# Performance work log

Hardware: AMD Instinct MI355X
Metric: run time of the kernel (lower is better)

Reference implementation:

```python
"""Hybrid bidirectional encoder block: parallel differential-attention and multi-head-latent-attention branches with per-channel sigmoid-gated merge, followed by a dense SwiGLU FFN.

Inputs:  x_prompt (BATCH, SEQ, D_MODEL), x_sample (DEC_BATCH, DEC_SEQ, D_MODEL), plus weights stacked on a leading DEPTH axis.
Outputs: (y_prompt (BATCH, SEQ, D_MODEL), y_sample (DEC_BATCH, DEC_SEQ, D_MODEL)), both computed with the same parameter arrays.
"""
import math
import jax, jax.numpy as jnp
from jax import lax
import numpy as np

D_MODEL = 2048
BATCH = 1
SEQ = 8192
DEPTH = 1
DEC_BATCH = 1
DEC_SEQ = 16384

DA_HEADS = 8
DA_QK_DIM = 64
DA_V_DIM = 2 * DA_QK_DIM
DA_ROT_DIM = DA_QK_DIM // 4
MLA_HEADS = 8
MLA_Q_RANK = 512
MLA_KV_RANK = 512
MLA_NOPE_DIM = 128
MLA_ROPE_DIM = 64
MLA_V_DIM = 128
ROPE_THETA = 500000.0
Q_BLOCK = 128
NORM_EPS = 1e-6
FFN_HIDDEN = -(-8 * D_MODEL // (3 * 256)) * 256
DA_Q_COLS = DA_HEADS * 2 * DA_QK_DIM
DA_K_COLS = DA_HEADS * 2 * DA_QK_DIM
DA_V_COLS = DA_HEADS * DA_V_DIM
GATE_COLS = 2 * D_MODEL
IN_COLS = DA_Q_COLS + DA_K_COLS + DA_V_COLS + MLA_Q_RANK + MLA_KV_RANK + MLA_ROPE_DIM + GATE_COLS
DA_OUT = DA_HEADS * DA_V_DIM
MLA_OUT = MLA_HEADS * MLA_V_DIM


def rmsnorm(x, g):
    xf = x.astype(jnp.float32)
    y = xf * lax.rsqrt(jnp.mean(xf * xf, axis=-1, keepdims=True) + NORM_EPS)
    return (y * g.astype(jnp.float32)).astype(x.dtype)


def rope(x, rot_dim):
    """Rotary (rotate-half) on the first rot_dim dims of the last axis; x is (B, S, ..., d)."""
    s = x.shape[1]
    pos = jnp.arange(s, dtype=jnp.float32)
    inv_freq = ROPE_THETA ** (-jnp.arange(0, rot_dim, 2, dtype=jnp.float32) / rot_dim)
    ang = pos[:, None] * inv_freq[None, :]
    ang = ang.reshape((s,) + (1,) * (x.ndim - 3) + (rot_dim // 2,))
    cos, sin = jnp.cos(ang), jnp.sin(ang)
    xr = x[..., :rot_dim].astype(jnp.float32)
    x1, x2 = xr[..., : rot_dim // 2], xr[..., rot_dim // 2:]
    rot = jnp.concatenate([x1 * cos - x2 * sin, x2 * cos + x1 * sin], axis=-1).astype(x.dtype)
    return jnp.concatenate([rot, x[..., rot_dim:]], axis=-1)


def to_blocks(t):
    """(B, S, ...) -> (S // Q_BLOCK, B, Q_BLOCK, ...)."""
    b, s = t.shape[:2]
    return jnp.moveaxis(t.reshape((b, s // Q_BLOCK, Q_BLOCK) + t.shape[2:]), 1, 0)


def from_blocks(t):
    """(nb, B, Q_BLOCK, ...) -> (B, S, ...)."""
    t = jnp.moveaxis(t, 0, 1)
    return t.reshape((t.shape[0], t.shape[1] * t.shape[2]) + t.shape[3:])


def softmax_f32(s, scale):
    return jax.nn.softmax(s.astype(jnp.float32) * scale, axis=-1)


def diff_attention(q, k, v, lam, subln_g, lambda_init):
    """q, k: (B, S, H, 2, DA_QK_DIM); v: (B, S, H, DA_V_DIM) -> (B, S, H*DA_V_DIM)."""
    b, s = q.shape[:2]
    scale = DA_QK_DIM ** -0.5
    k1, k2 = k[..., 0, :], k[..., 1, :]

    def block(qb):
        a1 = softmax_f32(jnp.einsum('bqhd,bkhd->bhqk', qb[..., 0, :], k1), scale)
        a2 = softmax_f32(jnp.einsum('bqhd,bkhd->bhqk', qb[..., 1, :], k2), scale)
        a = (a1 - lam * a2).astype(v.dtype)
        return jnp.einsum('bhqk,bkhd->bqhd', a, v)

    o = from_blocks(lax.map(block, to_blocks(q)))
    o = rmsnorm(o, subln_g) * (1.0 - lambda_init)
    return o.reshape(b, s, DA_OUT)


def mla_attention(c_q, c_kv, k_rope, q_norm_g, w_q_b, kv_norm_g, w_kv_b):
    """Latent attention: c_q (B,S,Q_RANK), c_kv (B,S,KV_RANK), k_rope (B,S,ROPE_DIM) -> (B,S,H*V)."""
    b, s = c_q.shape[:2]
    q = (rmsnorm(c_q, q_norm_g) @ w_q_b).reshape(b, s, MLA_HEADS, MLA_NOPE_DIM + MLA_ROPE_DIM)
    q_nope, q_rope = q[..., :MLA_NOPE_DIM], rope(q[..., MLA_NOPE_DIM:], MLA_ROPE_DIM)
    kv = (rmsnorm(c_kv, kv_norm_g) @ w_kv_b).reshape(b, s, MLA_HEADS, MLA_NOPE_DIM + MLA_V_DIM)
    k_nope, v = kv[..., :MLA_NOPE_DIM], kv[..., MLA_NOPE_DIM:]
    k_r = rope(k_rope[:, :, None, :], MLA_ROPE_DIM)[:, :, 0, :]
    scale = (MLA_NOPE_DIM + MLA_ROPE_DIM) ** -0.5

    def block(qs):
        qn, qr = qs
        sc = jnp.einsum('bqhd,bkhd->bhqk', qn, k_nope) + jnp.einsum('bqhd,bkd->bhqk', qr, k_r)
        p = softmax_f32(sc, scale).astype(v.dtype)
        return jnp.einsum('bhqk,bkhd->bqhd', p, v)

    o = from_blocks(lax.map(block, (to_blocks(q_nope), to_blocks(q_rope))))
    return o.reshape(b, s, MLA_OUT)


def encoder_layer(x, lambda_init, attn_norm_g, w_in, da_lambda_q1, da_lambda_k1, da_lambda_q2,
                  da_lambda_k2, da_subln_g, mla_q_norm_g, mla_w_q_b, mla_kv_norm_g, mla_w_kv_b,
                  w_branch_da, w_branch_mla, w_out, ffn_norm_g, w_gate, w_up, w_down):
    b, s, _ = x.shape
    h = rmsnorm(x, attn_norm_g)
    proj = h @ w_in
    cuts = np.cumsum([DA_Q_COLS, DA_K_COLS, DA_V_COLS, MLA_Q_RANK, MLA_KV_RANK, MLA_ROPE_DIM]).tolist()
    q_da, k_da, v_da, c_q, c_kv, k_rope, gate_logits = jnp.split(proj, cuts, axis=-1)
    q_da = rope(q_da.reshape(b, s, DA_HEADS, 2, DA_QK_DIM), DA_ROT_DIM)
    k_da = rope(k_da.reshape(b, s, DA_HEADS, 2, DA_QK_DIM), DA_ROT_DIM)
    v_da = v_da.reshape(b, s, DA_HEADS, DA_V_DIM)
    lam = (jnp.exp(jnp.sum(da_lambda_q1.astype(jnp.float32) * da_lambda_k1.astype(jnp.float32)))
           - jnp.exp(jnp.sum(da_lambda_q2.astype(jnp.float32) * da_lambda_k2.astype(jnp.float32)))
           + lambda_init)
    o_da = diff_attention(q_da, k_da, v_da, lam, da_subln_g, lambda_init)
    o_mla = mla_attention(c_q, c_kv, k_rope, mla_q_norm_g, mla_w_q_b, mla_kv_norm_g, mla_w_kv_b)
    gates = jax.nn.sigmoid(gate_logits.astype(jnp.float32)).astype(x.dtype)
    g_da, g_mla = gates[..., :D_MODEL], gates[..., D_MODEL:]
    merged = g_da * (o_da @ w_branch_da) + g_mla * (o_mla @ w_branch_mla)
    x = x + merged @ w_out
    h = rmsnorm(x, ffn_norm_g)
    x = x + (jax.nn.silu(h @ w_gate) * (h @ w_up)) @ w_down
    return x


def trunk(x, attn_norm_g, w_in, da_lambda_q1, da_lambda_k1, da_lambda_q2, da_lambda_k2, da_subln_g,
          mla_q_norm_g, mla_w_q_b, mla_kv_norm_g, mla_w_kv_b, w_branch_da, w_branch_mla, w_out,
          ffn_norm_g, w_gate, w_up, w_down, final_norm_g):
    for l in range(DEPTH):
        lambda_init = 0.8 - 0.6 * math.exp(-0.3 * l)
        x = encoder_layer(x, lambda_init, attn_norm_g[l], w_in[l], da_lambda_q1[l], da_lambda_k1[l],
                          da_lambda_q2[l], da_lambda_k2[l], da_subln_g[l], mla_q_norm_g[l], mla_w_q_b[l],
                          mla_kv_norm_g[l], mla_w_kv_b[l], w_branch_da[l], w_branch_mla[l], w_out[l],
                          ffn_norm_g[l], w_gate[l], w_up[l], w_down[l])
    return rmsnorm(x, final_norm_g)


def setup_inputs(seed: int = 0) -> dict:
    key = jax.random.key(seed)
    ks = jax.random.split(key, 24)

    def w(k, shape, fan_in):
        return jax.random.normal(k, shape, jnp.float32) * fan_in ** -0.5

    def gain(k, shape):
        return 1.0 + 0.02 * jax.random.normal(k, shape, jnp.float32)

    def lam(k):
        return 0.1 * jax.random.normal(k, (DEPTH, DA_QK_DIM), jnp.float32)

    return {
        "x_prompt": jax.random.normal(ks[0], (BATCH, SEQ, D_MODEL), jnp.float32),
        "x_sample": jax.random.normal(ks[1], (DEC_BATCH, DEC_SEQ, D_MODEL), jnp.float32),
        "attn_norm_g": gain(ks[2], (DEPTH, D_MODEL)),
        "w_in": w(ks[3], (DEPTH, D_MODEL, IN_COLS), D_MODEL),
        "da_lambda_q1": lam(ks[4]),
        "da_lambda_k1": lam(ks[5]),
        "da_lambda_q2": lam(ks[6]),
        "da_lambda_k2": lam(ks[7]),
        "da_subln_g": gain(ks[8], (DEPTH, DA_V_DIM)),
        "mla_q_norm_g": gain(ks[9], (DEPTH, MLA_Q_RANK)),
        "mla_w_q_b": w(ks[10], (DEPTH, MLA_Q_RANK, MLA_HEADS * (MLA_NOPE_DIM + MLA_ROPE_DIM)), MLA_Q_RANK),
        "mla_kv_norm_g": gain(ks[11], (DEPTH, MLA_KV_RANK)),
        "mla_w_kv_b": w(ks[12], (DEPTH, MLA_KV_RANK, MLA_HEADS * (MLA_NOPE_DIM + MLA_V_DIM)), MLA_KV_RANK),
        "w_branch_da": w(ks[13], (DEPTH, DA_OUT, D_MODEL), DA_OUT),
        "w_branch_mla": w(ks[14], (DEPTH, MLA_OUT, D_MODEL), MLA_OUT),
        "w_out": w(ks[15], (DEPTH, D_MODEL, D_MODEL), D_MODEL),
        "ffn_norm_g": gain(ks[16], (DEPTH, D_MODEL)),
        "w_gate": w(ks[17], (DEPTH, D_MODEL, FFN_HIDDEN), D_MODEL),
        "w_up": w(ks[18], (DEPTH, D_MODEL, FFN_HIDDEN), D_MODEL),
        "w_down": w(ks[19], (DEPTH, FFN_HIDDEN, D_MODEL), FFN_HIDDEN),
        "final_norm_g": gain(ks[20], (D_MODEL,)),
    }


def reference(x_prompt, x_sample, attn_norm_g, w_in, da_lambda_q1, da_lambda_k1, da_lambda_q2,
              da_lambda_k2, da_subln_g, mla_q_norm_g, mla_w_q_b, mla_kv_norm_g, mla_w_kv_b,
              w_branch_da, w_branch_mla, w_out, ffn_norm_g, w_gate, w_up, w_down, final_norm_g):
    params = (attn_norm_g, w_in, da_lambda_q1, da_lambda_k1, da_lambda_q2, da_lambda_k2, da_subln_g,
              mla_q_norm_g, mla_w_q_b, mla_kv_norm_g, mla_w_kv_b, w_branch_da, w_branch_mla, w_out,
              ffn_norm_g, w_gate, w_up, w_down, final_norm_g)
    y_prompt = trunk(x_prompt, *params)
    y_sample = trunk(x_sample, *params)
    return (y_prompt, y_sample)
```

## Files before the change

### kernel.hip

```cpp
#include <hip/hip_runtime.h>
#include <hip/hip_cooperative_groups.h>
#include <cstdio>
#include <cstdint>
namespace cg = cooperative_groups;

#define LAS __attribute__((address_space(3)))
typedef unsigned short bf16_t;
typedef short bf16x8 __attribute__((ext_vector_type(8)));
typedef short s16x4 __attribute__((ext_vector_type(4)));
typedef float f32x4 __attribute__((ext_vector_type(4)));
typedef float f32x16 __attribute__((ext_vector_type(16)));
typedef unsigned u32x4 __attribute__((ext_vector_type(4)));
typedef unsigned u32x2 __attribute__((ext_vector_type(2)));

constexpr int DM = 2048, S0 = 8192, S1 = 16384, T = S0 + S1;
constexpr int FF = 5632;
constexpr float EPS = 1e-6f;
constexpr float LOG2E = 1.4426950408889634f;

constexpr size_t MiB = 1u << 20;
constexpr size_t WS_SSQ = 0;
constexpr size_t WS_BAR = 2 * MiB;
constexpr size_t WS_RSTD = 2 * MiB + 256 * 1024;
constexpr size_t WS_TDA = 3 * MiB;
// ... 347 lines not shown
#pragma unroll
            for (int m = 0; m < 4; ++m) {
                const int row = row0 + ai * 128 + m * 16;
                const float* xr = row < S0 ? x0 + (size_t)row * DM : x1 + (size_t)(row - S0) * DM;
#pragma unroll
                for (int bj = 0; bj < 2; ++bj) {
                    const int col = pn * 256 + bj * 128 + cl;
                    const f32x4 a0 = *(const f32x4*)(xr + col) + acc[ai][bj][m][0], a1 = *(const f32x4*)(xr + col + 4) + acc[ai][bj][m][1];
                    *(u32x4*)(XB + (size_t)row * DM + col) = pack8(a0, a1);
                }
            }
    }
};
struct EpiX2 {
    static constexpr bool PERM = true;
    bf16_t* XB;
    __device__ __forceinline__ void operator()(AccRef acc, const pg8::Unit& u, int wr, int wc, int fr, int fq) const {
        const int pn = u.pn, row0 = u.pm * 256 + wr * 64 + fr, cl = wc * 32 + 8 * fq;
#pragma unroll
        for (int ai = 0; ai < 2; ++ai)
#pragma unroll
            for (int m = 0; m < 4; ++m) {
                const int row = row0 + ai * 128 + m * 16;
#pragma unroll
                for (int bj = 0; bj < 2; ++bj) {
                    const size_t off = (size_t)row * DM + pn * 256 + bj * 128 + cl;
                    f32x4 m0, m1; unpack8(*(const u32x4*)(XB + off), m0, m1);
                    *(u32x4*)(XB + off) = pack8(m0 + acc[ai][bj][m][0], m1 + acc[ai][bj][m][1]);
                }
            }
    }
};
struct EpiSwiGLU {
    static constexpr bool PERM = true;
    bf16_t* ACT; const float* rstd;
    __device__ __forceinline__ void operator()(AccRef acc, const pg8::Unit& u, int wr, int wc, int fr, int fq) const {
        const int pn = u.pn, row0 = u.pm * 256 + wr * 64 + fr, cl = wc * 32 + 8 * fq;
#pragma unroll
        for (int ai = 0; ai < 2; ++ai)
#pragma unroll
            for (int m = 0; m < 4; ++m) {
                const int row = row0 + ai * 128 + m * 16;
                const float rs = rstd[row];
                f32x4 a[2];
#pragma unroll
                for (int n = 0; n < 2; ++n) { const f32x4 gt = acc[ai][0][m][n] * rs, up = acc[ai][1][m][n] * rs;
#pragma unroll
                    for (int e = 0; e < 4; ++e) a[n][e] = gt[e] * sigmoidf_(gt[e]) * up[e]; }
                *(u32x4*)(ACT + (size_t)row * FF + pn * 128 + cl) = pack8(a[0], a[1]);
            }
    }
};

namespace att {
constexpr int KVBLK = 64, SHM_V = 16384, SHM_K = 16384, SHM_KR = 8192;
#define KSWZ(row, colB) ((row) * 256 + ((colB) ^ (((row) & 15) << 4)))
#define KRSWZ(row, colB) ((row) * 128 + ((colB) ^ ((((row) >> 1) & 7) << 4)))
#define SBAR() __builtin_amdgcn_sched_barrier(0)
__device__ __forceinline__ int crow(int r, int hi) { return (r & 3) + 8 * (r >> 2) + 4 * hi; }
template <int MODE> struct Cst { static constexpr float SCALE = MODE ? 0.07216878364870322f : 0.125f; static constexpr float C = SCALE * LOG2E; static constexpr float THRS = 8.0f / SCALE; };

template <int MODE> __device__ __forceinline__ void partialSM(f32x16& p0, f32x16& p1, float& m_reg, float& mn, float& alpha) {
    constexpr float C = Cst<MODE>::C;
    float pmax = p0[0];
#pragma unroll
    for (int r = 1; r < 16; ++r) pmax = fmaxf(pmax, p0[r]);
#pragma unroll
    for (int r = 0; r < 16; ++r) pmax = fmaxf(pmax, p1[r]);
    { auto rr = __builtin_amdgcn_permlane32_swap(__float_as_uint(pmax), __float_as_uint(pmax), false, false);
      pmax = fmaxf(__uint_as_float(rr[0]), __uint_as_float(rr[1])); }
    if (__builtin_expect(__all(pmax - m_reg <= Cst<MODE>::THRS), 1)) { mn = m_reg; alpha = 1.f; }
    else { mn = fmaxf(m_reg, pmax); alpha = __builtin_amdgcn_exp2f((m_reg - mn) * C); m_reg = mn; }
    const float mnC = -mn * C;
#pragma unroll
    for (int r = 0; r < 16; ++r) p0[r] = fmaf(p0[r], C, mnC);
#pragma unroll
    for (int r = 0; r < 16; ++r) p1[r] = fmaf(p1[r], C, mnC);
#pragma unroll
    for (int r = 0; r < 16; ++r) p0[r] = __builtin_amdgcn_exp2f(p0[r]);
}
__device__ __forceinline__ void finishSM(f32x16& p0, f32x16& p1, float alpha, float& l_reg, bf16x8& pa0, bf16x8& pa1, bf16x8& pa2, bf16x8& pa3) {
#pragma unroll
    for (int r = 0; r < 16; ++r) p1[r] = __builtin_amdgcn_exp2f(p1[r]);
    float ps = 0;
#pragma unroll
    for (int r = 0; r < 16; ++r) ps += p0[r];
#pragma unroll
    for (int r = 0; r < 16; ++r) ps += p1[r];
    { auto rr = __builtin_amdgcn_permlane32_swap(__float_as_uint(ps), __float_as_uint(ps), false, false);
      ps = __uint_as_float(rr[0]) + __uint_as_float(rr[1]); }
    l_reg = l_reg * alpha + ps;
#define PK4(P, BASE, OUT) do { unsigned a0 = cvt_pk_bf16(P[BASE + 0], P[BASE + 1]), a1 = cvt_pk_bf16(P[BASE + 2], P[BASE + 3]);   \
    unsigned b0 = cvt_pk_bf16(P[BASE + 4], P[BASE + 5]), b1 = cvt_pk_bf16(P[BASE + 6], P[BASE + 7]);                              \
    auto r0 = __builtin_amdgcn_permlane32_swap(a0, b0, false, false); auto r1 = __builtin_amdgcn_permlane32_swap(a1, b1, false, false); \
    u32x4 w = {r0[0], r1[0], r0[1], r1[1]}; OUT = *reinterpret_cast<bf16x8*>(&w); } while (0)
    PK4(p0, 0, pa0); PK4(p0, 8, pa1); PK4(p1, 0, pa2); PK4(p1, 8, pa3);
#undef PK4
}
template <int MODE> __device__ __forceinline__ void qkt(f32x16& p0, f32x16& p1, const LAS unsigned char* Kt, const LAS unsigned char* Krt, const bf16x8* qr, int r32, int hi, int comp) {
    p0 = f32x16{}; p1 = f32x16{};
    constexpr int NDN = MODE ? 8 : 4;
#pragma unroll
    for (int d0 = 0; d0 < NDN; ++d0) { const int cb = ((MODE ? 0 : comp * 64) + d0 * 16 + hi * 8) * 2;
        const bf16x8 b0 = *(const LAS bf16x8*)(Kt + KSWZ(r32, cb));
        const bf16x8 b1 = *(const LAS bf16x8*)(Kt + KSWZ(32 + r32, cb));
        p0 = __builtin_amdgcn_mfma_f32_32x32x16_bf16(b0, qr[d0], p0, 0, 0, 0);
        p1 = __builtin_amdgcn_mfma_f32_32x32x16_bf16(b1, qr[d0], p1, 0, 0, 0); }
    if constexpr (MODE == 1) {
#pragma unroll
        for (int d0 = 0; d0 < 4; ++d0) { const int cb = (d0 * 16 + hi * 8) * 2;
            const bf16x8 b0 = *(const LAS bf16x8*)(Krt + KRSWZ(r32, cb));
            const bf16x8 b1 = *(const LAS bf16x8*)(Krt + KRSWZ(32 + r32, cb));
            p0 = __builtin_amdgcn_mfma_f32_32x32x16_bf16(b0, qr[8 + d0], p0, 0, 0, 0);
            p1 = __builtin_amdgcn_mfma_f32_32x32x16_bf16(b1, qr[8 + d0], p1, 0, 0, 0); }
    }
}
__device__ __forceinline__ int v_st(int k, int c) { const int kk = (k & ~0xC) | ((k & 4) << 1) | ((k & 8) >> 1); return ((kk >> 3) * 4 + (c >> 5)) * 512 + ((kk & 7) * 32 + (c & 31)) * 2; }
__device__ __forceinline__ int v_rd_base(int lane) { return ((lane & 3) << 3) | (((lane >> 2) & 3) << 6) | (((lane >> 4) & 1) << 5) | (((lane >> 5) & 1) << 8); }
constexpr int v_rd_off(int d0, int ks, int half) { return d0 * 512 + ks * 4096 + half * 2048; }
template <int OFF> __device__ __forceinline__ s16x4 tr_read(int vb) {
    s16x4 r; asm volatile("ds_read_b64_tr_b16 %0, %1 offset:%2" : "=&v"(r) : "v"(vb), "i"(OFF) : "memory"); return r;
}
template <int D0> __device__ __forceinline__ void pv_one(f32x16& od, int vb, bf16x8 pa0, bf16x8 pa1, bf16x8 pa2, bf16x8 pa3) {
    const s16x4 l0 = tr_read<v_rd_off(D0, 0, 0)>(vb), h0 = tr_read<v_rd_off(D0, 0, 1)>(vb), l1 = tr_read<v_rd_off(D0, 1, 0)>(vb), h1 = tr_read<v_rd_off(D0, 1, 1)>(vb);
    const s16x4 l2 = tr_read<v_rd_off(D0, 2, 0)>(vb), h2 = tr_read<v_rd_off(D0, 2, 1)>(vb), l3 = tr_read<v_rd_off(D0, 3, 0)>(vb), h3 = tr_read<v_rd_off(D0, 3, 1)>(vb);
    asm volatile("s_waitcnt lgkmcnt(0)" ::: "memory"); SBAR();
#define PK(L, H) (bf16x8){L[0], L[1], L[2], L[3], H[0], H[1], H[2], H[3]}
    od = __builtin_amdgcn_mfma_f32_32x32x16_bf16(pa0, PK(l0, h0), od, 0, 0, 0);
    od = __builtin_amdgcn_mfma_f32_32x32x16_bf16(pa1, PK(l1, h1), od, 0, 0, 0);
    od = __builtin_amdgcn_mfma_f32_32x32x16_bf16(pa2, PK(l2, h2), od, 0, 0, 0);
    od = __builtin_amdgcn_mfma_f32_32x32x16_bf16(pa3, PK(l3, h3), od, 0, 0, 0);
#undef PK
}
__device__ __forceinline__ void pv_d0(f32x16* o, int vb, bf16x8 pa0, bf16x8 pa1, bf16x8 pa2, bf16x8 pa3) {
    pv_one<0>(o[0], vb, pa0, pa1, pa2, pa3); pv_one<1>(o[1], vb, pa0, pa1, pa2, pa3); pv_one<2>(o[2], vb, pa0, pa1, pa2, pa3); pv_one<3>(o[3], vb, pa0, pa1, pa2, pa3);
}
__device__ __forceinline__ bf16_t f2bf(float f) { return (bf16_t)(cvt_pk_bf16(f, f) & 0xffffu); }

template <int MODE>
__device__ __forceinline__ void attn_unit(LAS unsigned char* lds, const bf16_t* Qb, const bf16_t* __restrict__ Kh, const bf16_t* __restrict__ Krh, const bf16_t* __restrict__ Vh,
                                          int seq, bf16_t* Ob, float lam, const float* __restrict__ subg, int wv) {
    constexpr int ND = MODE ? 12 : 4, LDQ = MODE ? 1536 : 3072, LDK = MODE ? 2048 : 3072, LDO = MODE ? 1024 : 3072, SD = MODE ? 1 : 2;
    constexpr int OFF_V = 0, OFF_K = 2 * SHM_V, OFF_KR = OFF_K + 2 * SHM_K, OFF_WS = MODE ? OFF_KR + 2 * SHM_KR : OFF_KR;
    int tid = wv * 64 + lane_id(); asm volatile("" : "+v"(tid));
    const int wid = __builtin_amdgcn_readfirstlane(tid >> 6), lane = tid & 63, r32 = lane & 31, hi = lane >> 5;
    const int comp = MODE ? 0 : (wid >> 2), wq = MODE ? wid : (wid & 3);
    LAS float* wsf = (LAS float*)(lds + OFF_WS) + wid * 64; LAS float* li_l = wsf; LAS float* al_l = wsf + 32;
    float m_reg = -1e30f, l_reg = 0; f32x16 o[4] = {}; bf16x8 qr[ND];
    const bf16_t* Qw = Qb + (size_t)(wq * 32 + r32) * LDQ + comp * 64 + hi * 8;
#pragma unroll
    for (int d0 = 0; d0 < ND; ++d0) qr[d0] = *(const bf16x8*)(Qw + d0 * 16);
    const int sr = tid >> 4, sc = (tid & 15) * 8, vst0 = v_st(sr, sc), vst1 = v_st(32 + sr, sc);
    const int krr = tid >> 3, krc = (tid & 7) * 8;
    const int vb0 = (int)(unsigned)(uintptr_t)(lds + OFF_V) + v_rd_base(lane);
    struct Slot { bf16x8 vs0, vs1, ks0, ks1, kr; } sl[SD];
#define SLOAD(i, k0) do { sl[i].vs0 = *(const bf16x8*)(Vh + (size_t)((k0) + sr) * LDK + sc); sl[i].vs1 = *(const bf16x8*)(Vh + (size_t)((k0) + 32 + sr) * LDK + sc); \
    sl[i].ks0 = *(const bf16x8*)(Kh + (size_t)((k0) + sr) * LDK + sc); sl[i].ks1 = *(const bf16x8*)(Kh + (size_t)((k0) + 32 + sr) * LDK + sc); \
    if constexpr (MODE == 1) sl[i].kr = *(const bf16x8*)(Krh + (size_t)((k0) + krr) * 64 + krc); } while (0)
#define SWRITE(b, i) do { *(LAS bf16x8*)(lds + OFF_V + (b) * SHM_V + vst0) = sl[i].vs0; *(LAS bf16x8*)(lds + OFF_V + (b) * SHM_V + vst1) = sl[i].vs1; \
    *(LAS bf16x8*)(lds + OFF_K + (b) * SHM_K + KSWZ(sr, sc * 2)) = sl[i].ks0; *(LAS bf16x8*)(lds + OFF_K + (b) * SHM_K + KSWZ(32 + sr, sc * 2)) = sl[i].ks1; \
    if constexpr (MODE == 1) *(LAS bf16x8*)(lds + OFF_KR + (b) * SHM_KR + KRSWZ(krr, krc * 2)) = sl[i].kr; } while (0)
#define SWAIT() do { if constexpr (SD == 2) asm volatile("s_waitcnt vmcnt(4)" ::: "memory"); else asm volatile("s_waitcnt vmcnt(0)" ::: "memory"); } while (0)
#define RESC(a) do { if (__any((a) < 1.f)) { if (hi == 0) al_l[r32] = (a); asm volatile("s_waitcnt lgkmcnt(0)" ::: "memory"); \
    _Pragma("unroll") for (int d = 0; d < 4; ++d) _Pragma("unroll") for (int r = 0; r < 16; ++r) o[d][r] *= al_l[crow(r, hi)]; } } while (0)
#define KB(b) (lds + OFF_K + (b) * SHM_K)
#define KRB(b) (lds + OFF_KR + (b) * SHM_KR)
    f32x16 pA0, pA1, pB0, pB1; float mnA, mnB, alA, alB; bf16x8 pa0, pa1, pa2, pa3; const int NT = seq / KVBLK;
    constexpr int SE = 0, SO = SD - 1;
    SLOAD(SE, 0); asm volatile("s_waitcnt vmcnt(0)" ::: "memory"); SWRITE(0, SE); __syncthreads();
    qkt<MODE>(pA0, pA1, KB(0), KRB(0), qr, r32, hi, comp); partialSM<MODE>(pA0, pA1, m_reg, mnA, alA);
    SLOAD(SO, KVBLK); if constexpr (SD == 2) { if (2 < NT) SLOAD(SE, 2 * KVBLK); }
    SWAIT(); SWRITE(1, SO); __syncthreads();
    for (int j = 1; j + 1 < NT; j += 2) {
        SBAR(); qkt<MODE>(pB0, pB1, KB(1), KRB(1), qr, r32, hi, comp);
        finishSM(pA0, pA1, alA, l_reg, pa0, pa1, pa2, pa3); SBAR();
        SLOAD(SO, (j + SD) * KVBLK); SBAR();
        pv_d0(o, vb0, pa0, pa1, pa2, pa3); partialSM<MODE>(pB0, pB1, m_reg, mnB, alB);
        __syncthreads(); SWAIT(); SWRITE(0, SE);
        RESC(alB); __syncthreads();
        SBAR(); qkt<MODE>(pA0, pA1, KB(0), KRB(0), qr, r32, hi, comp);
        finishSM(pB0, pB1, alB, l_reg, pa0, pa1, pa2, pa3); SBAR();
        if (SD == 1 || j + 3 < NT) SLOAD(SE, (j + 1 + SD) * KVBLK); SBAR();
        pv_d0(o, vb0 + SHM_V, pa0, pa1, pa2, pa3); partialSM<MODE>(pA0, pA1, m_reg, mnA, alA);
        __syncthreads(); SWAIT(); SWRITE(1, SO);
        RESC(alA); __syncthreads();
    }
    SBAR(); qkt<MODE>(pB0, pB1, KB(1), KRB(1), qr, r32, hi, comp);
    finishSM(pA0, pA1, alA, l_reg, pa0, pa1, pa2, pa3); SBAR();
    pv_d0(o, vb0, pa0, pa1, pa2, pa3); partialSM<MODE>(pB0, pB1, m_reg, mnB, alB);
    __syncthreads(); RESC(alB);
    finishSM(pB0, pB1, alB, l_reg, pa0, pa1, pa2, pa3); SBAR();
    pv_d0(o, vb0 + SHM_V, pa0, pa1, pa2, pa3);
    if (hi == 0) li_l[r32] = l_reg; asm volatile("s_waitcnt lgkmcnt(0)" ::: "memory");
    float rli[16];
#pragma unroll
    for (int r = 0; r < 16; ++r) rli[r] = __builtin_amdgcn_rcpf(li_l[crow(r, hi)]);
    if constexpr (MODE == 1) {
        bf16_t* Ow = Ob + (size_t)(wq * 32) * LDO;
#pragma unroll
        for (int r = 0; r < 16; ++r) { const int orow = crow(r, hi);
#pragma unroll
            for (int d0 = 0; d0 < 4; ++d0) Ow[(size_t)orow * LDO + d0 * 32 + r32] = f2bf(o[d0][r] * rli[r]); }
        __syncthreads();
    } else {
        __syncthreads();
        LAS float* X = (LAS float*)lds + (size_t)wq * 4096 + lane;
        if (comp == 1) {
#pragma unroll
            for (int d0 = 0; d0 < 4; ++d0)
#pragma unroll
                for (int r = 0; r < 16; ++r) X[(d0 * 16 + r) * 64] = o[d0][r] * rli[r];
        }
        __syncthreads();
        if (comp == 0) {
            float ss[16];
#pragma unroll
            for (int r = 0; r < 16; ++r) { float s = 0.f;
#pragma unroll
                for (int d0 = 0; d0 < 4; ++d0) { const float v = o[d0][r] * rli[r] - lam * X[(d0 * 16 + r) * 64]; o[d0][r] = v; s += v * v; }
                ss[r] = s; }
#pragma unroll
            for (int r = 0; r < 16; ++r) { float s = ss[r];
                s += shx<1>(s); s += shx<2>(s); s += shx<4>(s); s += shx<8>(s); s += shx<16>(s);
                ss[r] = rsqrtf(s * (1.0f / 128.0f) + EPS) * 0.8f; }
            float gg[4];
#pragma unroll
            for (int d0 = 0; d0 < 4; ++d0) gg[d0] = subg[d0 * 32 + r32];
            bf16_t* Ow = Ob + (size_t)(wq * 32) * LDO;
#pragma unroll
            for (int r = 0; r < 16; ++r) { const int orow = crow(r, hi);
#pragma unroll
                for (int d0 = 0; d0 < 4; ++d0) Ow[(size_t)orow * LDO + d0 * 32 + r32] = f2bf(o[d0][r] * ss[r] * gg[d0]); }
        }
        __syncthreads();
    }
#undef SLOAD
#undef SWRITE
#undef SWAIT
#undef RESC
#undef KB
#undef KRB
}
}

struct ColSrc { const float* p; int ld; };
template <class Map>
__device__ __forceinline__ void transpose_items(const Map mp, int K, int Nout, bf16_t* WT, const float* gain, LAS float* scr, int gw, int ngw, int lane) {
    const int nblk = Nout / 32, nitems = (K / 64) * nblk;
    for (int it = gw; it < nitems; it += ngw) {
        const int kb = it / nblk, nb = it % nblk, k0 = 64 * kb, n0 = 32 * nb;
        const ColSrc cs = mp(n0 + (lane & 31));
#pragma unroll 8
        for (int i = 0; i < 32; ++i) { const int kk = 2 * i + (lane >> 5);
            float v = cs.p ? cs.p[(size_t)(k0 + kk) * cs.ld] : 0.f; if (gain) v *= gain[k0 + kk];
            scr[kk * 33 + (lane & 31)] = v; }
        asm volatile("s_waitcnt lgkmcnt(0)" ::: "memory");
        const int c = lane & 7;
#pragma unroll
        for (int j = 0; j < 4; ++j) { const int n = (lane >> 3) + 8 * j; const LAS float* s = scr + (8 * c) * 33 + n;
            u32x4 o; o.x = cvt_pk_bf16(s[0 * 33], s[1 * 33]); o.y = cvt_pk_bf16(s[2 * 33], s[3 * 33]); o.z = cvt_pk_bf16(s[4 * 33], s[5 * 33]); o.w = cvt_pk_bf16(s[6 * 33], s[7 * 33]);
            *(u32x4*)(WT + (size_t)(n0 + n) * K + k0 + 8 * c) = o; }
        asm volatile("s_waitcnt lgkmcnt(0)" ::: "memory");
    }
}
__device__ __forceinline__ int rope_src(int j, int ng) { const int g = j >> 3; if (g >= ng) return j; return ((j & 7) < 4 ? 0 : 4 * ng) + 4 * g + (j & 3); }
struct MapIn { const float* w;
    __device__ ColSrc operator()(int n) const {
        int src;
        if (n < 2048) src = (n & ~63) + rope_src(n & 63, 2);
        else if (n < 4096) src = n;
        else if (n < 4160) src = 4096 + rope_src(n - 4096, 8);
        else return ColSrc{nullptr, 0};
        return ColSrc{w + src, 8256}; } };
struct MapG { const float* w;
    __device__ ColSrc operator()(int n) const { return ColSrc{w + 4160 + n, 8256}; } };
struct MapQb { const float* w;
    __device__ ColSrc operator()(int n) const { const int blk = n >> 6; const int src = (blk % 3 == 2) ? (n & ~63) + rope_src(n & 63, 8) : n; return ColSrc{w + src, 1536}; } };
struct MapId { const float* w; int ld;
    __device__ ColSrc operator()(int n) const { return ColSrc{w + n, ld}; } };
struct MapGu { const float* wg; const float* wu;
    __device__ ColSrc operator()(int n) const { const int t = n >> 8, r = n & 255; return r < 128 ? ColSrc{wg + t * 128 + r, FF} : ColSrc{wu + t * 128 + (r - 128), FF}; } };

struct Args {
    const float* in[21]; float* out; unsigned char* ws;
};
constexpr int NWAVES = 8;
constexpr int LDS_BYTES = 147456;

__global__ void __launch_bounds__(NWAVES * 64, 2) fwd_mega(Args a) {
    extern __shared__ __attribute__((aligned(16))) unsigned char lds_raw[];
    LAS unsigned char* lds = (LAS unsigned char*)lds_raw;
    cg::grid_group grid = cg::this_grid();
    const int G = gridDim.x, bx = blockIdx.x;
    const int wv = __builtin_amdgcn_readfirstlane((int)threadIdx.x >> 6);
    volatile LAS unsigned* bst = (volatile LAS unsigned*)(lds + 139264);
    if (threadIdx.x < 2) bst[threadIdx.x] = 0u;
    const int vcu = (G % 8 == 0) ? (bx % 8) * (G / 8) + bx / 8 : bx;
#define PHASE_PTRS() \
    size_t zoff_ = 0; asm volatile("" : "+s"(zoff_)); unsigned char* ws = a.ws + zoff_; \
    int tid = wv * 64 + lane_id(); asm volatile("" : "+v"(tid)); const int lane = tid & 63, wave = wv; (void)lane; (void)wave; \
    const int gw = vcu * NWAVES + wave, ngw = G * NWAVES; (void)gw; (void)ngw; \
    const float* x0 = a.in[0]; const float* x1 = a.in[1]; (void)x0; (void)x1; \
    float* ssq_q = (float*)(ws + WS_SSQ); float* ssq_kv = (float*)(ws + WS_SSQ + MiB); float* rstd1 = (float*)(ws + WS_RSTD); (void)ssq_q; (void)ssq_kv; (void)rstd1; \
    float* tda = (float*)(ws + WS_TDA); float* tmla = (float*)(ws + WS_TMLA); (void)tda; (void)tmla; \
    bf16_t* Wi = (bf16_t*)(ws + WS_WI); bf16_t* Wg = (bf16_t*)(ws + WS_WG); bf16_t* Wqb = (bf16_t*)(ws + WS_WQB); bf16_t* Wkvb = (bf16_t*)(ws + WS_WKVB); bf16_t* Wbda = (bf16_t*)(ws + WS_WBDA); \
    bf16_t* Wbmla = (bf16_t*)(ws + WS_WBMLA); bf16_t* Wout = (bf16_t*)(ws + WS_WOUT); bf16_t* Wgu = (bf16_t*)(ws + WS_WGU); bf16_t* Wd = (bf16_t*)(ws + WS_WD); \
    bf16_t* QKV = (bf16_t*)(ws + WS_QKV); bf16_t* TMP = QKV; bf16_t* X1B = QKV; bf16_t* CQKV = (bf16_t*)(ws + WS_CQKV); bf16_t* OM = CQKV; bf16_t* KR = (bf16_t*)(ws + WS_KR); \
    bf16_t* XN = (bf16_t*)(ws + WS_XN); bf16_t* KVM = (bf16_t*)(ws + WS_KVM); bf16_t* MRG = KVM; bf16_t* QM = (bf16_t*)(ws + WS_QM); bf16_t* ACT = (bf16_t*)(ws + WS_ACT); \
    (void)Wi; (void)Wg; (void)Wqb; (void)Wkvb; (void)Wbda; (void)Wbmla; (void)Wout; (void)Wgu; (void)Wd; (void)QKV; (void)TMP; (void)X1B; (void)CQKV; (void)OM; (void)KR; (void)XN; (void)KVM; (void)MRG; (void)QM; (void)ACT;
#define GRID_BAR() xcd_barrier((unsigned*)(a.ws + WS_BAR), bst, wv == 0 && lane_id() == 0)

    {
        PHASE_PTRS();
        LAS float* scr = (LAS float*)(lds + wave * 16384);
        if (bx == 0) for (int i = tid; i < XCD_BAR_WORDS; i += 512) ((unsigned*)(ws + WS_BAR))[i] = 0u;
        for (int i = bx * 512 + tid; i < S1 * 40; i += G * 512) {
            const int pos = i / 40, k = i % 40;
            const float expo = k < 8 ? (float)k * (1.0f / 8.0f) : (float)(k - 8) * (1.0f / 32.0f);
            const float inv = __builtin_amdgcn_exp2f(-expo * 18.931568569324174f);
            const float ang = (float)pos * inv;
            const double rev = (double)ang * 0.15915494309189535; const float fr = (float)(rev - __builtin_rint(rev));
            const float c = __builtin_amdgcn_cosf(fr), sn = __builtin_amdgcn_sinf(fr);
            if (k < 8) { tda[(size_t)pos * 16 + k] = c; tda[(size_t)pos * 16 + 8 + k] = sn; }
            else { tmla[(size_t)pos * 64 + (k - 8)] = c; tmla[(size_t)pos * 64 + 32 + (k - 8)] = sn; }
        }
        transpose_items(MapIn{a.in[3]}, 2048, NINP, Wi, nullptr, scr, gw, ngw, lane);
        transpose_items(MapG{a.in[3]}, 2048, 4096, Wg, nullptr, scr, gw, ngw, lane);
        transpose_items(MapQb{a.in[10]}, 512, 1536, Wqb, a.in[9], scr, gw, ngw, lane);
        transpose_items(MapId{a.in[12], 2048}, 512, 2048, Wkvb, a.in[11], scr, gw, ngw, lane);
        transpose_items(MapId{a.in[13], 2048}, 1024, 2048, Wbda, nullptr, scr, gw, ngw, lane);
        transpose_items(MapId{a.in[14], 2048}, 1024, 2048, Wbmla, nullptr, scr, gw, ngw, lane);
        const float* gn = a.in[2];
        for (int m = gw; m < T; m += ngw) {
            const float* xr = m < S0 ? x0 + (size_t)m * DM : x1 + (size_t)(m - S0) * DM;
            f32x4 v[8]; float sq = 0.f;
#pragma unroll
            for (int j = 0; j < 8; ++j) { v[j] = *(const f32x4*)(xr + j * 256 + lane * 4); sq += sumsq4(v[j]); }
            const float rs = rsqrtf(wave_sum(sq) * (1.0f / DM) + EPS);
#pragma unroll
            for (int j = 0; j < 8; ++j) { const f32x4 gv = *(const f32x4*)(gn + j * 256 + lane * 4); const f32x4 y = v[j] * rs * gv;
                u32x2 w; w.x = cvt_pk_bf16(y[0], y[1]); w.y = cvt_pk_bf16(y[2], y[3]); *(u32x2*)(XN + (size_t)m * DM + j * 256 + lane * 4) = w; }
        }
    }
    grid.sync();
    if (wv == 0 && lane_id() == 0) (void)xb_add(&((unsigned*)(a.ws + WS_BAR))[XB_XCNT(xb_xcc_id())], 1u);
    {
        PHASE_PTRS();
        pg8::Gemm g{XN, Wi, T, NINP, 2048, 2048}; pg8::StaticOrder S; S.init(T, NINP, G, bx);
        EpiIn E{QKV, CQKV, KR, ssq_q, ssq_kv, tda, tmla};
        pg8::gemm_phase(lds, g, S, E, wv);
    }
    GRID_BAR();
    {
        PHASE_PTRS();
        pg8::Gemm g{CQKV, Wqb, T, 1536, 512, 1024}; pg8::StaticOrder S; S.init(T, 1536, G, bx);
        EpiQb E{QM, ssq_q, tmla};
        pg8::gemm_phase(lds, g, S, E, wv);
    }
    {
        PHASE_PTRS();
        pg8::Gemm g{CQKV + 512, Wkvb, T, 2048, 512, 1024}; pg8::StaticOrder S; S.init(T, 2048, G, bx);
        EpiScale E{KVM, 2048, ssq_kv, 1.0f / 512.0f};
        pg8::gemm_phase(lds, g, S, E, wv);
    }
    GRID_BAR();
    {
        PHASE_PTRS();
        float lam;
        { const float a1 = a.in[4][lane] * a.in[5][lane], a2 = a.in[6][lane] * a.in[7][lane];
          lam = __builtin_amdgcn_exp2f(wave_sum(a1) * LOG2E) - __builtin_amdgcn_exp2f(wave_sum(a2) * LOG2E) + 0.2f; }
        const float* subg = a.in[8];
        for (int u = vcu; u < 1024 + 512; u += G) {
            const bool smp = u < 1024; const int uu = smp ? u : u - 1024;
            const int h = (uu & 255) >> 5, qb = (uu >> 8) * 32 + (uu & 31);
            const int seq0 = smp ? S0 : 0, seq = smp ? S1 : S0;
            const bf16_t* base = QKV + (size_t)seq0 * 3072 + h * 128;
            bf16_t* qp = QKV + (size_t)(seq0 + qb * 128) * 3072 + h * 128;
            att::attn_unit<0>(lds, qp, base + 1024, nullptr, base + 2048, seq, qp, lam, subg, wv);
        }
        for (int u = vcu; u < 512 + 256; u += G) {
            const bool smp = u < 512; const int uu = smp ? u : u - 512;
            const int h = (uu & 255) >> 5, qb = (uu >> 8) * 32 + (uu & 31);
            const int seq0 = smp ? S0 : 0, seq = smp ? S1 : S0;
            const bf16_t* qp = QM + (size_t)(seq0 + qb * 256) * 1536 + h * 192;
            const bf16_t* kp = KVM + (size_t)seq0 * 2048 + h * 256;
            att::attn_unit<1>(lds, qp, kp, KR + (size_t)seq0 * 64, kp + 128, seq, OM + (size_t)(seq0 + qb * 256) * 1024 + h * 128, 0.f, nullptr, wv);
        }
    }
    GRID_BAR();
    {
        PHASE_PTRS();
        LAS float* scr = (LAS float*)(lds + wave * 16384);
        transpose_items(MapId{a.in[15], 2048}, 2048, 2048, Wout, nullptr, scr, gw, ngw, lane);
        __syncthreads();
    }
    {
        PHASE_PTRS();
        pg8::Gemm g{QKV, Wbda, T, 2048, 1024, 3072}; pg8::StaticOrder S; S.init(T, 2048, G, bx);
        EpiPlain E{MRG, 2048};
        pg8::gemm_phase(lds, g, S, E, wv);
    }
    {
        PHASE_PTRS();
        pg8::Gemm g{XN, Wg, T, 2048, 2048, 2048}; pg8::StaticOrder S; S.init(T, 2048, G, bx);
        EpiGate<0> E{MRG, nullptr};
        pg8::gemm_phase(lds, g, S, E, wv);
    }
    GRID_BAR();
    {
        PHASE_PTRS();
        pg8::Gemm g{OM, Wbmla, T, 2048, 1024, 1024}; pg8::StaticOrder S; S.init(T, 2048, G, bx);
        EpiPlain E{TMP, 2048};
        pg8::gemm_phase(lds, g, S, E, wv);
    }
    {
        PHASE_PTRS();
        pg8::Gemm g{XN, Wg + (size_t)2048 * 2048, T, 2048, 2048, 2048}; pg8::StaticOrder S; S.init(T, 2048, G, bx);
        EpiGate<1> E{MRG, TMP};
        pg8::gemm_phase(lds, g, S, E, wv);
    }
    GRID_BAR();
    {
        PHASE_PTRS();
        pg8::Gemm g{MRG, Wout, T, 2048, 2048, 2048}; pg8::StaticOrder S; S.init(T, 2048, G, bx);
        EpiX1 E{x0, x1, X1B};
        pg8::gemm_phase(lds, g, S, E, wv);
    }
    GRID_BAR();
    {
        PHASE_PTRS();
        LAS float* scr = (LAS float*)(lds + wave * 16384);
        transpose_items(MapGu{a.in[17], a.in[18]}, 2048, 11264, Wgu, a.in[16], scr, gw, ngw, lane);
        transpose_items(MapId{a.in[19], 2048}, FF, 2048, Wd, nullptr, scr, gw, ngw, lane);
        for (int m = gw; m < T; m += ngw) {
            float sq = 0.f;
#pragma unroll
            for (int j = 0; j < 4; ++j) { f32x4 p, q; unpack8(*(const u32x4*)(X1B + (size_t)m * DM + j * 512 + lane * 8), p, q); sq += sumsq4(p) + sumsq4(q); }
            sq = wave_sum(sq);
            if (lane == 0) rstd1[m] = rsqrtf(sq * (1.0f / DM) + EPS);
        }
        __syncthreads();
    }
    GRID_BAR();
    {
        PHASE_PTRS();
        pg8::Gemm g{X1B, Wgu, T, 11264, 2048, 2048}; pg8::StaticOrder S; S.init(T, 11264, G, bx);
        EpiSwiGLU E{ACT, rstd1};
        pg8::gemm_phase(lds, g, S, E, wv);
    }
    GRID_BAR();
    {
        PHASE_PTRS();
        pg8::Gemm g{ACT, Wd, T, 2048, FF, FF}; pg8::StaticOrder S; S.init(T, 2048, G, bx);
        EpiX2 E{X1B};
        pg8::gemm_phase(lds, g, S, E, wv);
    }
    GRID_BAR();
    {
        PHASE_PTRS();
        const float* gn = a.in[20];
        for (int m = gw; m < T; m += ngw) {
            f32x4 v[8]; float sq = 0.f;
// ... 33 lines not shown
```

Measured before the change: 7.492 ms.

## Restructure attention loop into three-stage LDS ring with interleaved PV and softmax

Replaces the double-buffered K/V staging in the attention unit with a three-slot rotating LDS ring, so one global-load register slot suffices. The PV matmul is split per output chunk and interleaved with the next tile's max/exp softmax work, with optional prefetch of V fragments. The row-sum reduction is vectorized to packed two-wide adds. Probe-only macros are added to duplicate attention work for timing; they are off by default. The larger LDS footprint and the heavier instruction interleave risk lower occupancy or register pressure.

```diff
diff --git a/kernel.hip b/kernel.hip
--- a/kernel.hip
+++ b/kernel.hip
@@ -453,11 +453,13 @@
 __device__ __forceinline__ void finishSM(f32x16& p0, f32x16& p1, float alpha, float& l_reg, bf16x8& pa0, bf16x8& pa1, bf16x8& pa2, bf16x8& pa3) {
 #pragma unroll
     for (int r = 0; r < 16; ++r) p1[r] = __builtin_amdgcn_exp2f(p1[r]);
-    float ps = 0;
-#pragma unroll
-    for (int r = 0; r < 16; ++r) ps += p0[r];
-#pragma unroll
-    for (int r = 0; r < 16; ++r) ps += p1[r];
+    typedef float f32x2 __attribute__((ext_vector_type(2)));
+    f32x2 s2 = (f32x2){p0[0], p0[1]};
+#pragma unroll
+    for (int r = 2; r < 16; r += 2) s2 += (f32x2){p0[r], p0[r + 1]};
+#pragma unroll
+    for (int r = 0; r < 16; r += 2) s2 += (f32x2){p1[r], p1[r + 1]};
+    float ps = s2.x + s2.y;
     { auto rr = __builtin_amdgcn_permlane32_swap(__float_as_uint(ps), __float_as_uint(ps), false, false);
       ps = __uint_as_float(rr[0]) + __uint_as_float(rr[1]); }
     l_reg = l_reg * alpha + ps;
@@ -506,13 +508,66 @@
 __device__ __forceinline__ void pv_d0(f32x16* o, int vb, bf16x8 pa0, bf16x8 pa1, bf16x8 pa2, bf16x8 pa3) {
     pv_one<0>(o[0], vb, pa0, pa1, pa2, pa3); pv_one<1>(o[1], vb, pa0, pa1, pa2, pa3); pv_one<2>(o[2], vb, pa0, pa1, pa2, pa3); pv_one<3>(o[3], vb, pa0, pa1, pa2, pa3);
 }
+struct VFrag { s16x4 l0, h0, l1, h1, l2, h2, l3, h3; };
+template <int D0> __device__ __forceinline__ void v_frag_read(VFrag& f, int vb) {
+    f.l0 = tr_read<v_rd_off(D0, 0, 0)>(vb); f.h0 = tr_read<v_rd_off(D0, 0, 1)>(vb); f.l1 = tr_read<v_rd_off(D0, 1, 0)>(vb); f.h1 = tr_read<v_rd_off(D0, 1, 1)>(vb);
+    f.l2 = tr_read<v_rd_off(D0, 2, 0)>(vb); f.h2 = tr_read<v_rd_off(D0, 2, 1)>(vb); f.l3 = tr_read<v_rd_off(D0, 3, 0)>(vb); f.h3 = tr_read<v_rd_off(D0, 3, 1)>(vb);
+}
+__device__ __forceinline__ void pv_mma(f32x16& od, const VFrag& f, bf16x8 pa0, bf16x8 pa1, bf16x8 pa2, bf16x8 pa3) {
+#define PK(L, H) (bf16x8){L[0], L[1], L[2], L[3], H[0], H[1], H[2], H[3]}
+    od = __builtin_amdgcn_mfma_f32_32x32x16_bf16(pa0, PK(f.l0, f.h0), od, 0, 0, 0);
+    od = __builtin_amdgcn_mfma_f32_32x32x16_bf16(pa1, PK(f.l1, f.h1), od, 0, 0, 0);
+    od = __builtin_amdgcn_mfma_f32_32x32x16_bf16(pa2, PK(f.l2, f.h2), od, 0, 0, 0);
+    od = __builtin_amdgcn_mfma_f32_32x32x16_bf16(pa3, PK(f.l3, f.h3), od, 0, 0, 0);
+#undef PK
+}
+#define LW(n) asm volatile("s_waitcnt lgkmcnt(" #n ")" ::: "memory")
+template <int MODE, bool PF> __device__ __forceinline__ void pv_partial(f32x16* o, int vb, bf16x8 pa0, bf16x8 pa1, bf16x8 pa2, bf16x8 pa3, f32x16& p0, f32x16& p1, float& m_reg, float& alpha) {
+    constexpr float C = Cst<MODE>::C;
+    VFrag fa, fb;
+    v_frag_read<0>(fa, vb);
+    if constexpr (PF) { v_frag_read<1>(fb, vb); LW(8); } else LW(0);
+    SBAR();
+    pv_mma(o[0], fa, pa0, pa1, pa2, pa3);
+    float pm0 = p0[0];
+#pragma unroll
+    for (int r = 1; r < 16; ++r) pm0 = fmaxf(pm0, p0[r]);
+    if constexpr (PF) { v_frag_read<2>(fa, vb); LW(8); } else { v_frag_read<1>(fb, vb); LW(0); }
+    SBAR();
+    pv_mma(o[1], fb, pa0, pa1, pa2, pa3);
+    float pmax = pm0;
+#pragma unroll
+    for (int r = 0; r < 16; ++r) pmax = fmaxf(pmax, p1[r]);
+    { auto rr = __builtin_amdgcn_permlane32_swap(__float_as_uint(pmax), __float_as_uint(pmax), false, false);
+      pmax = fmaxf(__uint_as_float(rr[0]), __uint_as_float(rr[1])); }
+    const float mn = (pmax - m_reg > Cst<MODE>::THRS) ? fmaxf(m_reg, pmax) : m_reg;
+    alpha = __builtin_amdgcn_exp2f((m_reg - mn) * C); m_reg = mn;
+    const float mnC = -mn * C;
+    if constexpr (PF) { v_frag_read<3>(fb, vb); LW(8); } else { v_frag_read<2>(fa, vb); LW(0); }
+    SBAR();
+    pv_mma(o[2], fa, pa0, pa1, pa2, pa3);
+#pragma unroll
+    for (int r = 0; r < 16; ++r) p0[r] = fmaf(p0[r], C, mnC);
+#pragma unroll
+    for (int r = 0; r < 16; ++r) p1[r] = fmaf(p1[r], C, mnC);
+#pragma unroll
+    for (int r = 0; r < 8; ++r) p0[r] = __builtin_amdgcn_exp2f(p0[r]);
+    if constexpr (PF) { LW(0); } else { v_frag_read<3>(fb, vb); LW(0); }
+    SBAR();
+    pv_mma(o[3], fb, pa0, pa1, pa2, pa3);
+#pragma unroll
+    for (int r = 8; r < 16; ++r) p0[r] = __builtin_amdgcn_exp2f(p0[r]);
+    asm volatile("" : "+v"(p0), "+v"(p1));
+}
+#undef LW
 __device__ __forceinline__ bf16_t f2bf(float f) { return (bf16_t)(cvt_pk_bf16(f, f) & 0xffffu); }
 
-template <int MODE>
+template <int MODE, bool STORE = true>
 __device__ __forceinline__ void attn_unit(LAS unsigned char* lds, const bf16_t* Qb, const bf16_t* __restrict__ Kh, const bf16_t* __restrict__ Krh, const bf16_t* __restrict__ Vh,
                                           int seq, bf16_t* Ob, float lam, const float* __restrict__ subg, int wv) {
-    constexpr int ND = MODE ? 12 : 4, LDQ = MODE ? 1536 : 3072, LDK = MODE ? 2048 : 3072, LDO = MODE ? 1024 : 3072, SD = MODE ? 1 : 2;
-    constexpr int OFF_V = 0, OFF_K = 2 * SHM_V, OFF_KR = OFF_K + 2 * SHM_K, OFF_WS = MODE ? OFF_KR + 2 * SHM_KR : OFF_KR;
+    constexpr int ND = MODE ? 12 : 4, LDQ = MODE ? 1536 : 3072, LDK = MODE ? 2048 : 3072, LDO = MODE ? 1024 : 3072;
+    constexpr bool PFV = (MODE == 0);
+    constexpr int STG = SHM_V + SHM_K + (MODE ? SHM_KR : 0), OFF_WS = 3 * STG;
     int tid = wv * 64 + lane_id(); asm volatile("" : "+v"(tid));
     const int wid = __builtin_amdgcn_readfirstlane(tid >> 6), lane = tid & 63, r32 = lane & 31, hi = lane >> 5;
     const int comp = MODE ? 0 : (wid >> 2), wq = MODE ? wid : (wid & 3);
@@ -523,45 +578,44 @@
     for (int d0 = 0; d0 < ND; ++d0) qr[d0] = *(const bf16x8*)(Qw + d0 * 16);
     const int sr = tid >> 4, sc = (tid & 15) * 8, vst0 = v_st(sr, sc), vst1 = v_st(32 + sr, sc);
     const int krr = tid >> 3, krc = (tid & 7) * 8;
-    const int vb0 = (int)(unsigned)(uintptr_t)(lds + OFF_V) + v_rd_base(lane);
-    struct Slot { bf16x8 vs0, vs1, ks0, ks1, kr; } sl[SD];
-#define SLOAD(i, k0) do { sl[i].vs0 = *(const bf16x8*)(Vh + (size_t)((k0) + sr) * LDK + sc); sl[i].vs1 = *(const bf16x8*)(Vh + (size_t)((k0) + 32 + sr) * LDK + sc); \
-    sl[i].ks0 = *(const bf16x8*)(Kh + (size_t)((k0) + sr) * LDK + sc); sl[i].ks1 = *(const bf16x8*)(Kh + (size_t)((k0) + 32 + sr) * LDK + sc); \
-    if constexpr (MODE == 1) sl[i].kr = *(const bf16x8*)(Krh + (size_t)((k0) + krr) * 64 + krc); } while (0)
-#define SWRITE(b, i) do { *(LAS bf16x8*)(lds + OFF_V + (b) * SHM_V + vst0) = sl[i].vs0; *(LAS bf16x8*)(lds + OFF_V + (b) * SHM_V + vst1) = sl[i].vs1; \
-    *(LAS bf16x8*)(lds + OFF_K + (b) * SHM_K + KSWZ(sr, sc * 2)) = sl[i].ks0; *(LAS bf16x8*)(lds + OFF_K + (b) * SHM_K + KSWZ(32 + sr, sc * 2)) = sl[i].ks1; \
-    if constexpr (MODE == 1) *(LAS bf16x8*)(lds + OFF_KR + (b) * SHM_KR + KRSWZ(krr, krc * 2)) = sl[i].kr; } while (0)
-#define SWAIT() do { if constexpr (SD == 2) asm volatile("s_waitcnt vmcnt(4)" ::: "memory"); else asm volatile("s_waitcnt vmcnt(0)" ::: "memory"); } while (0)
+    const int vb0 = (int)(unsigned)(uintptr_t)lds + v_rd_base(lane);
+    struct Slot { bf16x8 vs0, vs1, ks0, ks1, kr; } sl;
+#define SLOAD(k0) do { sl.vs0 = *(const bf16x8*)(Vh + (size_t)((k0) + sr) * LDK + sc); sl.vs1 = *(const bf16x8*)(Vh + (size_t)((k0) + 32 + sr) * LDK + sc); \
+    sl.ks0 = *(const bf16x8*)(Kh + (size_t)((k0) + sr) * LDK + sc); sl.ks1 = *(const bf16x8*)(Kh + (size_t)((k0) + 32 + sr) * LDK + sc); \
+    if constexpr (MODE == 1) sl.kr = *(const bf16x8*)(Krh + (size_t)((k0) + krr) * 64 + krc); } while (0)
+#define SWRITE(so) do { *(LAS bf16x8*)(lds + (so) + vst0) = sl.vs0; *(LAS bf16x8*)(lds + (so) + vst1) = sl.vs1; \
+    *(LAS bf16x8*)(lds + (so) + SHM_V + KSWZ(sr, sc * 2)) = sl.ks0; *(LAS bf16x8*)(lds + (so) + SHM_V + KSWZ(32 + sr, sc * 2)) = sl.ks1; \
+    if constexpr (MODE == 1) *(LAS bf16x8*)(lds + (so) + SHM_V + SHM_K + KRSWZ(krr, krc * 2)) = sl.kr; } while (0)
 #define RESC(a) do { if (__any((a) < 1.f)) { if (hi == 0) al_l[r32] = (a); asm volatile("s_waitcnt lgkmcnt(0)" ::: "memory"); \
     _Pragma("unroll") for (int d = 0; d < 4; ++d) _Pragma("unroll") for (int r = 0; r < 16; ++r) o[d][r] *= al_l[crow(r, hi)]; } } while (0)
-#define KB(b) (lds + OFF_K + (b) * SHM_K)
-#define KRB(b) (lds + OFF_KR + (b) * SHM_KR)
-    f32x16 pA0, pA1, pB0, pB1; float mnA, mnB, alA, alB; bf16x8 pa0, pa1, pa2, pa3; const int NT = seq / KVBLK;
-    constexpr int SE = 0, SO = SD - 1;
-    SLOAD(SE, 0); asm volatile("s_waitcnt vmcnt(0)" ::: "memory"); SWRITE(0, SE); __syncthreads();
+#define KB(so) (lds + (so) + SHM_V)
+#define KRB(so) (lds + (so) + SHM_V + SHM_K)
+#define LBAR() asm volatile("s_waitcnt lgkmcnt(0)\n\ts_barrier" ::: "memory")
+#define ROT() do { const int t_ = s_prev; s_prev = s_cur; s_cur = s_next; s_next = t_; } while (0)
+#define ITER(jj, PC0, PC1, alC, PP0, PP1, alP) do { \
+    if ((jj) + 1 < NT) SWRITE(s_next); \
+    if ((jj) + 2 < NT) SLOAD(((jj) + 2) * KVBLK); \
+    SBAR(); qkt<MODE>(PC0, PC1, KB(s_cur), KRB(s_cur), qr, r32, hi, comp); \
+    finishSM(PP0, PP1, alP, l_reg, pa0, pa1, pa2, pa3); SBAR(); \
+    pv_partial<MODE, PFV>(o, vb0 + s_prev, pa0, pa1, pa2, pa3, PC0, PC1, m_reg, alC); \
+    RESC(alC); LBAR(); ROT(); } while (0)
+    f32x16 pA0, pA1, pB0, pB1; float mnA, alA, alB; bf16x8 pa0, pa1, pa2, pa3; const int NT = seq / KVBLK;
+    int s_prev = 0, s_cur = STG, s_next = 2 * STG;
+    SLOAD(0); SWRITE(0); SLOAD(KVBLK); LBAR();
+    SWRITE(STG); if (2 < NT) SLOAD(2 * KVBLK);
     qkt<MODE>(pA0, pA1, KB(0), KRB(0), qr, r32, hi, comp); partialSM<MODE>(pA0, pA1, m_reg, mnA, alA);
-    SLOAD(SO, KVBLK); if constexpr (SD == 2) { if (2 < NT) SLOAD(SE, 2 * KVBLK); }
-    SWAIT(); SWRITE(1, SO); __syncthreads();
-    for (int j = 1; j + 1 < NT; j += 2) {
-        SBAR(); qkt<MODE>(pB0, pB1, KB(1), KRB(1), qr, r32, hi, comp);
-        finishSM(pA0, pA1, alA, l_reg, pa0, pa1, pa2, pa3); SBAR();
-        SLOAD(SO, (j + SD) * KVBLK); SBAR();
-        pv_d0(o, vb0, pa0, pa1, pa2, pa3); partialSM<MODE>(pB0, pB1, m_reg, mnB, alB);
-        __syncthreads(); SWAIT(); SWRITE(0, SE);
-        RESC(alB); __syncthreads();
-        SBAR(); qkt<MODE>(pA0, pA1, KB(0), KRB(0), qr, r32, hi, comp);
-        finishSM(pB0, pB1, alB, l_reg, pa0, pa1, pa2, pa3); SBAR();
-        if (SD == 1 || j + 3 < NT) SLOAD(SE, (j + 1 + SD) * KVBLK); SBAR();
-        pv_d0(o, vb0 + SHM_V, pa0, pa1, pa2, pa3); partialSM<MODE>(pA0, pA1, m_reg, mnA, alA);
-        __syncthreads(); SWAIT(); SWRITE(1, SO);
-        RESC(alA); __syncthreads();
-    }
-    SBAR(); qkt<MODE>(pB0, pB1, KB(1), KRB(1), qr, r32, hi, comp);
+    LBAR();
+    int j = 1;
+    for (; j + 2 < NT; j += 2) {
+        ITER(j, pB0, pB1, alB, pA0, pA1, alA);
+        ITER(j + 1, pA0, pA1, alA, pB0, pB1, alB);
+    }
+    SBAR(); qkt<MODE>(pB0, pB1, KB(s_cur), KRB(s_cur), qr, r32, hi, comp);
     finishSM(pA0, pA1, alA, l_reg, pa0, pa1, pa2, pa3); SBAR();
-    pv_d0(o, vb0, pa0, pa1, pa2, pa3); partialSM<MODE>(pB0, pB1, m_reg, mnB, alB);
-    __syncthreads(); RESC(alB);
+    pv_partial<MODE, PFV>(o, vb0 + s_prev, pa0, pa1, pa2, pa3, pB0, pB1, m_reg, alB);
+    RESC(alB);
     finishSM(pB0, pB1, alB, l_reg, pa0, pa1, pa2, pa3); SBAR();
-    pv_d0(o, vb0 + SHM_V, pa0, pa1, pa2, pa3);
+    pv_d0(o, vb0 + s_cur, pa0, pa1, pa2, pa3);
     if (hi == 0) li_l[r32] = l_reg; asm volatile("s_waitcnt lgkmcnt(0)" ::: "memory");
     float rli[16];
 #pragma unroll
@@ -601,16 +655,18 @@
 #pragma unroll
             for (int r = 0; r < 16; ++r) { const int orow = crow(r, hi);
 #pragma unroll
-                for (int d0 = 0; d0 < 4; ++d0) Ow[(size_t)orow * LDO + d0 * 32 + r32] = f2bf(o[d0][r] * ss[r] * gg[d0]); }
+                for (int d0 = 0; d0 < 4; ++d0) { const bf16_t val = f2bf(o[d0][r] * ss[r] * gg[d0]); if (STORE || val == 0x7fc1) Ow[(size_t)orow * LDO + d0 * 32 + r32] = val; } }
         }
         __syncthreads();
     }
 #undef SLOAD
 #undef SWRITE
-#undef SWAIT
 #undef RESC
 #undef KB
 #undef KRB
+#undef LBAR
+#undef ROT
+#undef ITER
 }
 }
 
@@ -741,6 +797,16 @@
         { const float a1 = a.in[4][lane] * a.in[5][lane], a2 = a.in[6][lane] * a.in[7][lane];
           lam = __builtin_amdgcn_exp2f(wave_sum(a1) * LOG2E) - __builtin_amdgcn_exp2f(wave_sum(a2) * LOG2E) + 0.2f; }
         const float* subg = a.in[8];
+#ifdef PROBE_DA2
+        for (int u = vcu; u < 1024 + 512; u += G) {
+            const bool smp = u < 1024; const int uu = smp ? u : u - 1024;
+            const int h = (uu & 255) >> 5, qb = (uu >> 8) * 32 + (uu & 31);
+            const int seq0 = smp ? S0 : 0, seq = smp ? S1 : S0;
+            const bf16_t* base = QKV + (size_t)seq0 * 3072 + h * 128;
+            bf16_t* qp = QKV + (size_t)(seq0 + qb * 128) * 3072 + h * 128;
+            att::attn_unit<0, false>(lds, qp, base + 1024, nullptr, base + 2048, seq, qp, lam, subg, wv);
+        }
+#endif
         for (int u = vcu; u < 1024 + 512; u += G) {
             const bool smp = u < 1024; const int uu = smp ? u : u - 1024;
             const int h = (uu & 255) >> 5, qb = (uu >> 8) * 32 + (uu & 31);
@@ -749,6 +815,9 @@
             bf16_t* qp = QKV + (size_t)(seq0 + qb * 128) * 3072 + h * 128;
             att::attn_unit<0>(lds, qp, base + 1024, nullptr, base + 2048, seq, qp, lam, subg, wv);
         }
+#ifdef PROBE_MLA2
+        for (int rep_ = 0; rep_ < 2; ++rep_)
+#endif
         for (int u = vcu; u < 512 + 256; u += G) {
             const bool smp = u < 512; const int uu = smp ? u : u - 512;
             const int h = (uu & 255) >> 5, qb = (uu >> 8) * 32 + (uu & 31);
```

Result: no change. 7.385 ms (-1.4%).
